# Performance work log

Hardware: AMD Instinct MI355X
Metric: run time of the kernel (lower is better)

Reference implementation:

```python
import math
import jax, jax.numpy as jnp
from jax import lax

D_MODEL = 2048
BATCH = 4
SEQ = 4096
DEPTH = 4

N_MEM = 256
N_MIXERS = 3
BRANCH_WIDTH = D_MODEL
MEM_HEADS = 4
MEM_HEAD_DIM = 128
MEM_WIDTH = MEM_HEADS * MEM_HEAD_DIM
MIX_WIDTH = BRANCH_WIDTH - MEM_WIDTH

SWA_HEAD_DIM = 64
SWA_Q_HEADS = MIX_WIDTH // SWA_HEAD_DIM
SWA_KV_HEADS = SWA_Q_HEADS // 8
SWA_WINDOW = 128

MOBA_HEAD_DIM = 128
MOBA_HEADS = MIX_WIDTH // MOBA_HEAD_DIM
MOBA_BLOCK = 256
MOBA_TOPK = 3
MOBA_Q_CHUNK = 32

RET_HEADS = 6
RET_V_DIM = MIX_WIDTH // RET_HEADS
RET_QK_DIM = RET_V_DIM // 2
RET_CHUNK = 128
RET_THETA = 10000.0

ROPE_THETA = 500000.0
ROPE_FRACTION = 4
EPS = 1e-6

IN_COLS = (
    SWA_Q_HEADS * SWA_HEAD_DIM + 2 * SWA_KV_HEADS * SWA_HEAD_DIM + MEM_WIDTH + BRANCH_WIDTH,
    3 * MIX_WIDTH + MEM_WIDTH + BRANCH_WIDTH,
    2 * RET_HEADS * RET_QK_DIM + RET_HEADS * RET_V_DIM + MEM_WIDTH + BRANCH_WIDTH,
)


F32 = jnp.float32


def rmsnorm(x, g):
    xf = x.astype(F32)
    y = xf * lax.rsqrt(jnp.mean(xf * xf, axis=-1, keepdims=True) + EPS)
    return (y * g.astype(F32)).astype(x.dtype)


def rope_angles(positions, rot_dim, theta):
    inv = theta ** (-jnp.arange(0, rot_dim, 2, dtype=F32) / rot_dim)
    ang = positions.astype(F32)[..., None] * inv
    return jnp.cos(ang)[:, :, None, :], jnp.sin(ang)[:, :, None, :]


def apply_rope(x, cos, sin):
    r = 2 * cos.shape[-1]
    xf = x[..., :r].astype(F32)
    x1, x2 = xf[..., : r // 2], xf[..., r // 2:]
    rot = jnp.concatenate([x1 * cos - x2 * sin, x2 * cos + x1 * sin], axis=-1).astype(x.dtype)
    return jnp.concatenate([rot, x[..., r:]], axis=-1)


def swa_sink_attention(q, k, v, sinks):
    B, S, Hq, dh = q.shape
    Hkv = k.shape[2]
    G = Hq // Hkv
    W = SWA_WINDOW
    nb = S // W
    qb = q.reshape(B, nb, W, Hkv, G, dh)

    def with_prev(t):
        tb = t.reshape(B, nb, W, Hkv, dh)
        prev = jnp.pad(tb, ((0, 0), (1, 0), (0, 0), (0, 0), (0, 0)))[:, :-1]
        return jnp.concatenate([prev, tb], axis=2)

    kb, vb = with_prev(k), with_prev(v)
    s = jnp.einsum('bnqhgd,bnkhd->bnhgqk', qb, kb, preferred_element_type=F32) * (dh ** -0.5)
    qi = jnp.arange(W)[:, None] + W
    ki = jnp.arange(2 * W)[None, :]
    blk = jnp.arange(nb)[:, None, None]
    valid = (ki <= qi) & (ki > qi - W) & ((blk > 0) | (ki >= W))
    s = jnp.where(valid[None, :, None, None], s, -jnp.inf)
    sink = sinks.astype(F32).reshape(1, 1, Hkv, G, 1, 1)
    m = jnp.maximum(jnp.max(s, axis=-1, keepdims=True), sink)
    p = jnp.exp(s - m)
    p = p / (jnp.sum(p, axis=-1, keepdims=True) + jnp.exp(sink - m))
    o = jnp.einsum('bnhgqk,bnkhd->bnqhgd', p.astype(v.dtype), vb)
    return o.reshape(B, S, Hq * dh)


def moba_attention(q, k, v):
    B, S, H, dh = q.shape
    L = MOBA_BLOCK
    C = MOBA_Q_CHUNK
    Sp = -(-S // L) * L
    nblk = Sp // L
    pad = ((0, 0), (0, Sp - S), (0, 0), (0, 0))
    qh = jnp.pad(q, pad).transpose(0, 2, 1, 3)
    kb = jnp.pad(k, pad).transpose(0, 2, 1, 3).reshape(B, H, nblk, L, dh)
    vb = jnp.pad(v, pad).transpose(0, 2, 1, 3).reshape(B, H, nblk, L, dh)
    scale = dh ** -0.5
    q_blk = jnp.arange(Sp) // L
    n_sel = min(MOBA_TOPK, nblk - 1)
    if n_sel > 0:
        kmean = jnp.mean(kb.astype(F32), axis=3)
        gate = jnp.einsum('bhsd,bhnd->bhsn', qh.astype(F32), kmean)
        past = jnp.arange(nblk)[None, :] < q_blk[:, None]
        gate = jnp.where(past, gate, -jnp.inf)
        _, sel = lax.top_k(gate, n_sel)
        sel_valid = sel < q_blk[:, None]
        bi = jnp.arange(B)[:, None, None, None]
        hi = jnp.arange(H)[None, :, None, None]

    def chunk_fn(c):
        start = c * C
        qc = lax.dynamic_slice_in_dim(qh, start, C, axis=2)
        own = start // L
        k_own = lax.dynamic_index_in_dim(kb, own, axis=2, keepdims=False)
        v_own = lax.dynamic_index_in_dim(vb, own, axis=2, keepdims=False)
        pos = start + jnp.arange(C)
        own_mask = (own * L + jnp.arange(L))[None, :] <= pos[:, None]
        s_own = jnp.einsum('bhqd,bhkd->bhqk', qc, k_own, preferred_element_type=F32) * scale
        s_own = jnp.where(own_mask, s_own, -jnp.inf)
        if n_sel > 0:
            sel_c = lax.dynamic_slice_in_dim(sel, start, C, axis=2)
            val_c = lax.dynamic_slice_in_dim(sel_valid, start, C, axis=2)
            k_sel = kb[bi, hi, sel_c]
            v_sel = vb[bi, hi, sel_c]
            s_sel = jnp.einsum('bhqd,bhqnkd->bhqnk', qc, k_sel, preferred_element_type=F32) * scale
            s_sel = jnp.where(val_c[..., None], s_sel, -jnp.inf).reshape(B, H, C, n_sel * L)
            p = jax.nn.softmax(jnp.concatenate([s_sel, s_own], axis=-1), axis=-1).astype(v.dtype)
            p_sel = p[..., : n_sel * L].reshape(B, H, C, n_sel, L)
            o = (jnp.einsum('bhqnk,bhqnkd->bhqd', p_sel, v_sel)
                 + jnp.einsum('bhqk,bhkd->bhqd', p[..., n_sel * L:], v_own))
        else:
            p = jax.nn.softmax(s_own, axis=-1).astype(v.dtype)
            o = jnp.einsum('bhqk,bhkd->bhqd', p, v_own)
        return o

    out = lax.map(chunk_fn, jnp.arange(Sp // C))
    out = out.transpose(1, 0, 3, 2, 4).reshape(B, Sp, H * dh)
    return out[:, :S]


def retention(q, k, v):
    B, S, H, dk = q.shape
    dv = v.shape[-1]
    T = RET_CHUNK
    nc = S // T
    log_g = jnp.log1p(-jnp.exp(jnp.linspace(math.log(1.0 / 32), math.log(1.0 / 512), H, dtype=F32)))
    k = k * (dk ** -0.5)
    qc = q.reshape(B, nc, T, H, dk)
    kc = k.reshape(B, nc, T, H, dk)
    vc = v.reshape(B, nc, T, H, dv)
    i = jnp.arange(T, dtype=F32)
    diff = i[:, None] - i[None, :]
    decay = jnp.where(diff >= 0, jnp.exp(jnp.maximum(diff, 0.0)[None] * log_g[:, None, None]), 0.0)
    s = jnp.einsum('bnqhd,bnkhd->bnhqk', qc, kc, preferred_element_type=F32) * decay[None, None]
    inner = jnp.einsum('bnhqk,bnkhe->bnqhe', s.astype(v.dtype), vc).astype(F32)
    zeta = jnp.exp((T - 1 - i)[:, None] * log_g[None, :])
    kv = jnp.einsum('bnkhd,bnkhe->bnhde', kc.astype(F32) * zeta[:, :, None], vc.astype(F32))
    g_chunk = jnp.exp(T * log_g)[None, :, None, None]

    def step(R, kv_n):
        return g_chunk * R + kv_n, R

    _, R_prev = lax.scan(step, jnp.zeros((B, H, dk, dv), F32), kv.transpose(1, 0, 2, 3, 4))
    xi = jnp.exp((i + 1)[:, None] * log_g[None, :])
    cross = jnp.einsum('bnqhd,nbhde->bnqhe', qc.astype(F32) * xi[:, :, None], R_prev)
    o = inner + cross
    o = o * lax.rsqrt(jnp.mean(o * o, axis=-1, keepdims=True) + EPS)
    return o.reshape(B, S, H * dv).astype(v.dtype)


def memory_attention(qm, mem_k, mem_v):
    B, S, Hm, dm = qm.shape
    s = jnp.einsum('bshd,bnhd->bhsn', qm, mem_k, preferred_element_type=F32) * (dm ** -0.5)
    p = jax.nn.softmax(s, axis=-1).astype(mem_v.dtype)
    return jnp.einsum('bhsn,bnhd->bshd', p, mem_v).reshape(B, S, Hm * dm)


def hybrid_layer(x, mixer_id, g, w_in, w_out, sinks, rope_a, rope_b, rope_c, mem_k, mem_v):
    B, S, _ = x.shape
    h = rmsnorm(x, g)
    proj = h @ w_in
    n_mix = w_in.shape[1] - MEM_WIDTH - BRANCH_WIDTH
    mix_in = proj[..., :n_mix]
    qm = proj[..., n_mix:n_mix + MEM_WIDTH].reshape(B, S, MEM_HEADS, MEM_HEAD_DIM)
    z = proj[..., n_mix + MEM_WIDTH:]
    if mixer_id == 0:
        nq = SWA_Q_HEADS * SWA_HEAD_DIM
        nkv = SWA_KV_HEADS * SWA_HEAD_DIM
        q = mix_in[..., :nq].reshape(B, S, SWA_Q_HEADS, SWA_HEAD_DIM)
        k = mix_in[..., nq:nq + nkv].reshape(B, S, SWA_KV_HEADS, SWA_HEAD_DIM)
        v = mix_in[..., nq + nkv:].reshape(B, S, SWA_KV_HEADS, SWA_HEAD_DIM)
        q, k = apply_rope(q, *rope_a), apply_rope(k, *rope_a)
        mix_out = swa_sink_attention(q, k, v, sinks)
    elif mixer_id == 1:
        q, k, v = [t.reshape(B, S, MOBA_HEADS, MOBA_HEAD_DIM) for t in jnp.split(mix_in, 3, axis=-1)]
        q, k = apply_rope(q, *rope_b), apply_rope(k, *rope_b)
        mix_out = moba_attention(q, k, v)
    else:
        nqk = RET_HEADS * RET_QK_DIM
        q = mix_in[..., :nqk].reshape(B, S, RET_HEADS, RET_QK_DIM)
        k = mix_in[..., nqk:2 * nqk].reshape(B, S, RET_HEADS, RET_QK_DIM)
        v = mix_in[..., 2 * nqk:].reshape(B, S, RET_HEADS, RET_V_DIM)
        q, k = apply_rope(q, *rope_c), apply_rope(k, *rope_c)
        mix_out = retention(q, k, v)
    mem_out = memory_attention(qm, mem_k, mem_v)
    y = jnp.concatenate([mix_out, mem_out], axis=-1) * jax.nn.silu(z)
    return x + y @ w_out


def setup_inputs(seed: int = 0) -> dict:
    key = jax.random.key(seed)
    keys = jax.random.split(key, 4 + 4 * DEPTH + 1)
    out = {}
    out['x'] = jax.random.normal(keys[0], (BATCH, SEQ, D_MODEL), F32)
    out['mem'] = jax.random.normal(keys[1], (BATCH, N_MEM, D_MODEL), F32)
    out['positions'] = jnp.broadcast_to(jnp.arange(SEQ, dtype=jnp.int32), (BATCH, SEQ))
    out['mem_norm'] = 1.0 + 0.02 * jax.random.normal(keys[2], (D_MODEL,), F32)
    out['w_mem_kv'] = jax.random.normal(keys[3], (D_MODEL, 2 * MEM_WIDTH), F32) * D_MODEL ** -0.5
    for i in range(DEPTH):
        kg, ki, ks, ko = keys[4 + 4 * i: 8 + 4 * i]
        mid = i % N_MIXERS
        out[f'norm_{i}'] = 1.0 + 0.02 * jax.random.normal(kg, (D_MODEL,), F32)
        out[f'w_in_{i}'] = jax.random.normal(ki, (D_MODEL, IN_COLS[mid]), F32) * D_MODEL ** -0.5
        if mid == 0:
            out[f'sinks_{i}'] = jax.random.normal(ks, (SWA_Q_HEADS,), F32)
        out[f'w_out_{i}'] = jax.random.normal(ko, (BRANCH_WIDTH, D_MODEL), F32) * (0.5 * BRANCH_WIDTH ** -0.5)
    out['final_norm'] = 1.0 + 0.02 * jax.random.normal(keys[-1], (D_MODEL,), F32)
    return out


def reference(x, mem, positions, mem_norm, w_mem_kv,
              norm_0, w_in_0, sinks_0, w_out_0,
              norm_1, w_in_1, w_out_1,
              norm_2, w_in_2, w_out_2,
              norm_3, w_in_3, sinks_3, w_out_3,
              final_norm):
    B = x.shape[0]
    layers = [(norm_0, w_in_0, w_out_0, sinks_0),
              (norm_1, w_in_1, w_out_1, None),
              (norm_2, w_in_2, w_out_2, None),
              (norm_3, w_in_3, w_out_3, sinks_3)]
    mkv = rmsnorm(mem, mem_norm) @ w_mem_kv
    mem_k = mkv[..., :MEM_WIDTH].reshape(B, N_MEM, MEM_HEADS, MEM_HEAD_DIM)
    mem_v = mkv[..., MEM_WIDTH:].reshape(B, N_MEM, MEM_HEADS, MEM_HEAD_DIM)
    rope_a = rope_angles(positions, SWA_HEAD_DIM // ROPE_FRACTION, ROPE_THETA)
    rope_b = rope_angles(positions, MOBA_HEAD_DIM // ROPE_FRACTION, ROPE_THETA)
    rope_c = rope_angles(positions, RET_QK_DIM, RET_THETA)
    h = x
    for i in range(DEPTH):
        g, w_in, w_out, sinks = layers[i]
        h = hybrid_layer(h, i % N_MIXERS, g, w_in, w_out, sinks, rope_a, rope_b, rope_c, mem_k, mem_v)
    return rmsnorm(h, final_norm)
```

## Files before the change

kernel.hip:

```cpp
#include <hip/hip_runtime.h>
#include <hip/hip_cooperative_groups.h>
#include <cstdio>
#include <cstdint>
namespace cg = cooperative_groups;
#define GAS __attribute__((address_space(1)))
namespace pg8 {
#define PG8_LAS __attribute__((address_space(3)))
typedef unsigned short bf16_t;
typedef short bf16x8 __attribute__((ext_vector_type(8)));
typedef float f32x4 __attribute__((ext_vector_type(4)));
typedef unsigned u32x4 __attribute__((ext_vector_type(4)));
constexpr int BM = 256, BK = 64, HALF = 128, HTB = HALF * BK * 2  , STAGE_BYTES = 8 * HTB, NXCD = 8, WGM = 8;

__host__ __device__ __forceinline__ int lds_byte(int r, int c) { const int st = (r >> 4) * 2 + (c >> 5), rr = r & 15, cc = c & 31, ob = rr * 64 + cc * 2; return st * 1024 + (ob ^ (((ob >> 9) & 1) << 5)); }
__host__ __device__ __forceinline__ void stage_rc(int b, int& R, int& C) { const int st = b / 1024, sb = b % 1024, swz = sb ^ (((sb >> 9) & 1) << 5); R = (st >> 1) * 16 + swz / 64; C = (st & 1) * 32 + (swz % 64) / 2; }
__host__ __device__ __forceinline__ int perm32(int rho) { const int n = rho >> 4, i = rho & 15; return 8 * (i >> 2) + 4 * n + (i & 3); }

struct Unit { int pm, pn; };
struct Gemm { const bf16_t* A; const bf16_t* Bt; int lda, K; };

struct StaticOrder {
    int nM, nN, nwg, G, c;
    __host__ __device__ void init(int M, int N, int G_, int c_) { nM = M / BM; nN = N / BM; nwg = nM * nN; G = G_; c = c_; }
    __host__ __device__ bool next(int i, Unit& u) const {
        const long L = (long)i * G + c; if (L >= nwg || c < 0) return false;
        int wgid = (int)L; { const int q = nwg / NXCD, r = nwg % NXCD, xcd = wgid % NXCD, off = wgid / NXCD; wgid = (xcd < r ? xcd * (q + 1) : r * (q + 1) + (xcd - r) * q) + off; }
        const int nig = WGM * nN, gid = wgid / nig, fm = gid * WGM, gsz = (nM - fm) < WGM ? (nM - fm) : WGM;
        u.pm = fm + ((wgid % nig) % gsz); u.pn = (wgid % nig) / gsz; return true;
    }
    __device__ __forceinline__ void a_ready(const Unit&) const {}
    __device__ __forceinline__ void done(const Unit&) const {}
};

__device__ __forceinline__ unsigned cvt_pk_bf16(float lo, float hi) { unsigned r; asm volatile("v_cvt_pk_bf16_f32 %0, %1, %2" : "=v"(r) : "v"(lo), "v"(hi)); return r; }
constexpr int NB = 4, SEQ = 4096, DMODEL = 2048, MTOK = NB * SEQ, NMEMTOK = 256, LDP = 7168;
constexpr float EPSN = 1e-6f;
__host__ __device__ constexpr int nc_of(int mid)   { return mid == 0 ? 4480 : (mid == 1 ? 7168 : 5632); }
__host__ __device__ constexpr int npad_of(int mid) { return mid == 0 ? 4608 : (mid == 1 ? 7168 : 5632); }
__host__ __device__ constexpr int nmix_of(int mid) { return mid == 0 ? 1920 : (mid == 1 ? 4608 : 3072); }

struct GDesc { int dst0, dst1, rope, rstr; float scale; };
__device__ __forceinline__ GDesc gdesc(int mid, int j0) {
    GDesc d; d.dst0 = j0; d.dst1 = j0 + 4; d.rope = -1; d.rstr = 0; d.scale = 1.f;
    const float L2E = 1.4426950408889634f, R128 = 0.08838834764831845f;
    if (mid == 0) {
        if (j0 >= 4480) { d.dst0 = -1; return d; }
        if (j0 < 1728) { const int hb = j0 & ~63, lg = (j0 & 63) >> 3;
            if (lg < 2) { d.dst0 = hb + 4 * lg; d.dst1 = hb + 8 + 4 * lg; d.rope = 4 * lg; d.rstr = 16; }
            if (j0 < 1536) d.scale = 0.125f * L2E; }
        else if (j0 >= 1920 && j0 < 2432) d.scale = R128 * L2E;
    } else if (mid == 1) {
        if (j0 < 3072) { const int hb = j0 & ~127, lg = (j0 & 127) >> 3;
            if (lg < 4) { d.dst0 = hb + 4 * lg; d.dst1 = hb + 16 + 4 * lg; d.rope = MTOK * 16 + 4 * lg; d.rstr = 32; }
            if (j0 < 1536) d.scale = R128 * L2E; }
        else if (j0 >= 4608 && j0 < 5120) d.scale = R128 * L2E;
    } else if (mid == 2) {
        if (j0 < 1536) { const int hb = j0 & ~127, lg = (j0 & 127) >> 3;
            d.dst0 = hb + 4 * lg; d.dst1 = hb + 64 + 4 * lg; d.rope = MTOK * 48 + 4 * lg; d.rstr = 128;
            if (j0 >= 768) d.scale = R128; }
        else if (j0 >= 3072 && j0 < 3584) d.scale = R128 * L2E;
    }
    return d;
}
__device__ __forceinline__ int src_col(int mid, int j) { const GDesc d = gdesc(mid, j & ~7); if (d.dst0 < 0) return -1; return (j & 4) ? d.dst1 + (j & 3) : d.dst0 + (j & 3); }

typedef unsigned u32x2 __attribute__((ext_vector_type(2)));
struct EpiIn {
    static constexpr bool PERM = true, AFTER_DRAIN = false;
    bf16_t* O; int ldc, mid; const float* rss; const float* rope0;
    __device__ __forceinline__ void operator()(const f32x4 (&acc)[2][2][4][2], const Unit& u, int wr, int wc, int fr, int fq) const {
        const int row0 = u.pm * BM + wr * 64 + fr;
        GDesc d[2];
#pragma unroll
        for (int bj = 0; bj < 2; ++bj) d[bj] = gdesc(mid, u.pn * BM + bj * HALF + wc * 32 + 8 * fq);
#pragma unroll
        for (int ai = 0; ai < 2; ++ai)
#pragma unroll
            for (int m = 0; m < 4; ++m) {
                const int r = row0 + ai * HALF + m * 16;
                const float s = __builtin_amdgcn_rsqf(*((const GAS float*)rss + r) * (1.0f / DMODEL) + EPSN);
                bf16_t* rowp = O + (size_t)r * ldc;
#pragma unroll
                for (int bj = 0; bj < 2; ++bj) {
                    if (d[bj].dst0 < 0) continue;
                    const float sc = s * d[bj].scale;
                    f32x4 v0 = acc[ai][bj][m][0] * sc, v1 = acc[ai][bj][m][1] * sc;
                    if (d[bj].rope >= 0) {
                        const float* t = rope0 + d[bj].rope + (size_t)r * d[bj].rstr; const int F = d[bj].rstr >> 1;
                        const f32x4 c = *(const GAS f32x4*)t, sn = *(const GAS f32x4*)(t + F);
                        const f32x4 n0 = v0 * c - v1 * sn, n1 = v1 * c + v0 * sn; v0 = n0; v1 = n1;
                    }
                    u32x2 w0, w1; w0.x = cvt_pk_bf16(v0[0], v0[1]); w0.y = cvt_pk_bf16(v0[2], v0[3]); w1.x = cvt_pk_bf16(v1[0], v1[1]); w1.y = cvt_pk_bf16(v1[2], v1[3]);
                    if (d[bj].dst1 == d[bj].dst0 + 4) { u32x4 w; w.x = w0.x; w.y = w0.y; w.z = w1.x; w.w = w1.y; *(GAS u32x4*)(rowp + d[bj].dst0) = w; }
                    else { *(GAS u32x2*)(rowp + d[bj].dst0) = w0; *(GAS u32x2*)(rowp + d[bj].dst1) = w1; }
                }
            }
    }
};
struct EpiOut {
    static constexpr bool PERM = true, AFTER_DRAIN = false;
    const float* basef; float* out; bf16_t* hb; float* rssn; int mode;
    __device__ __forceinline__ void operator()(const f32x4 (&acc)[2][2][4][2], const Unit& u, int wr, int wc, int fr, int fq) const {
        const int row0 = u.pm * BM + wr * 64 + fr, col0 = u.pn * BM + wc * 32 + 8 * fq;
#pragma unroll
        for (int ai = 0; ai < 2; ++ai)
#pragma unroll
            for (int m = 0; m < 4; ++m) {
                const int r = row0 + ai * HALF + m * 16; float ss = 0.f;
#pragma unroll
                for (int bj = 0; bj < 2; ++bj) {
                    const size_t off = (size_t)r * DMODEL + col0 + bj * HALF;
                    f32x4 b0, b1;
                    if (mode == 0) { b0 = *(const GAS f32x4*)(basef + off); b1 = *(const GAS f32x4*)(basef + off + 4); }
                    else { const u32x4 hw = *(const GAS u32x4*)(hb + off);
                        b0 = (f32x4){__builtin_bit_cast(float, hw.x << 16), __builtin_bit_cast(float, hw.x & 0xffff0000u), __builtin_bit_cast(float, hw.y << 16), __builtin_bit_cast(float, hw.y & 0xffff0000u)};
                        b1 = (f32x4){__builtin_bit_cast(float, hw.z << 16), __builtin_bit_cast(float, hw.z & 0xffff0000u), __builtin_bit_cast(float, hw.w << 16), __builtin_bit_cast(float, hw.w & 0xffff0000u)}; }
                    const f32x4 v0 = acc[ai][bj][m][0] + b0, v1 = acc[ai][bj][m][1] + b1;
                    if (mode == 2) { *(GAS f32x4*)(out + off) = v0; *(GAS f32x4*)(out + off + 4) = v1; }
                    else { u32x4 w; w.x = cvt_pk_bf16(v0[0], v0[1]); w.y = cvt_pk_bf16(v0[2], v0[3]); w.z = cvt_pk_bf16(v1[0], v1[1]); w.w = cvt_pk_bf16(v1[2], v1[3]);
                        *(GAS u32x4*)(hb + off) = w; }
                    ss += (v0[0] * v0[0] + v0[1] * v0[1]) + (v0[2] * v0[2] + v0[3] * v0[3]) + (v1[0] * v1[0] + v1[1] * v1[1]) + (v1[2] * v1[2] + v1[3] * v1[3]);
                }
                ss += __shfl_xor(ss, 16); ss += __shfl_xor(ss, 32);
                if (fq == 0) (void)__hip_atomic_fetch_add((GAS float*)(rssn + r), ss, __ATOMIC_RELAXED, __HIP_MEMORY_SCOPE_AGENT);
                if (m & 1) asm volatile("" ::: "memory");
            }
    }
};

template <class Epi, class Sched, bool ALIGN_EPI = false, bool SP2 = false>
__device__ __forceinline__ void gemm_phase(PG8_LAS unsigned char* lds, const Gemm g, const Sched& S, const Epi& E) {
    int tid_ = threadIdx.x; asm volatile("" : "+v"(tid_));
    const int tid = tid_, wid = __builtin_amdgcn_readfirstlane(tid >> 6), lane = tid & 63, wr = wid >> 2, wc = wid & 3, fr = lane & 15, fq = lane >> 4;
    const int K = g.K, nt = K / BK;
    unsigned voffA[2], voffB[2];
#pragma unroll
    for (int i = 0; i < 2; ++i) { int R, C; stage_rc(tid * 16 + i * 8192, R, C); const int Rb = Epi::PERM ? ((R & ~31) + perm32(R & 31)) : R;
        voffA[i] = (unsigned)(R * g.lda + C) * 2u; voffB[i] = (unsigned)(Rb * K + C) * 2u; }
    const size_t kstep = (size_t)(BK * 2);
    const size_t hstepA = (size_t)HALF * g.lda * 2, hstepB = (size_t)HALF * K * 2;
    const size_t tstepA = 2 * hstepA, tstepB = 2 * hstepB;
    const unsigned ldsw = (unsigned)wid * 1024u;
    const int aoff = lds_byte(wr * 64 + fr, fq * 8), boff = lds_byte(wc * 32 + fr, fq * 8);
#define PG8_SA(b, h) (((b) * 2 + (h)) * HTB)
#define PG8_SB(b, h) ((4 + (b) * 2 + (h)) * HTB)
#define PG8_STAGE(bufoff, gbase, voff) do { _Pragma("unroll") for (int _i = 0; _i < 2; ++_i) \
        __builtin_amdgcn_global_load_lds((const unsigned*)((const char*)(gbase) + (voff)[_i]), (PG8_LAS unsigned*)(lds + (bufoff) + ldsw + _i * 8192), 16, 0, 0); } while (0)
#define PG8_LDA(dst, b, h) do { _Pragma("unroll") for (int m = 0; m < 4; ++m) _Pragma("unroll") for (int k = 0; k < 2; ++k) dst[m][k] = *(const PG8_LAS bf16x8*)(lds + PG8_SA(b, h) + aoff + m * 2048 + k * 1024); } while (0)
#define PG8_LDB(dst, b, h) do { _Pragma("unroll") for (int n = 0; n < 2; ++n) _Pragma("unroll") for (int k = 0; k < 2; ++k) dst[n][k] = *(const PG8_LAS bf16x8*)(lds + PG8_SB(b, h) + boff + n * 2048 + k * 1024); } while (0)
#define PG8_MMA(ai, bj, At, Bt) do { __builtin_amdgcn_s_setprio(1); _Pragma("unroll") for (int m = 0; m < 4; ++m) _Pragma("unroll") for (int n = 0; n < 2; ++n) _Pragma("unroll") for (int k = 0; k < 2; ++k) \
        acc[ai][bj][m][n] = __builtin_amdgcn_mfma_f32_16x16x32_bf16(Bt[n][k], At[m][k], acc[ai][bj][m][n], 0, 0, 0); __builtin_amdgcn_s_setprio(0); } while (0)
#define PG8_WAIT_V(n) asm volatile("s_waitcnt vmcnt(" #n ")" ::: "memory")
#define PG8_WAIT_L(n) asm volatile("s_waitcnt lgkmcnt(" #n ")" ::: "memory")
#define PG8_BAR __builtin_amdgcn_s_barrier()
#define PG8_SCHED __builtin_amdgcn_sched_barrier(0)
    Unit cur, nxt; int ui = 0;
    if (!S.next(0, cur)) return;
    f32x4 acc[2][2][4][2];
#pragma unroll
    for (int a = 0; a < 2; ++a)
#pragma unroll
        for (int b = 0; b < 2; ++b)
#pragma unroll
            for (int m = 0; m < 4; ++m)
#pragma unroll
                for (int n = 0; n < 2; ++n) acc[a][b][m][n] = (f32x4){0.f, 0.f, 0.f, 0.f};
    bf16x8 At[4][2], B0[2][2], B1[2][2];
    const char* cA = (const char*)g.A + (size_t)cur.pm * tstepA; const char* cB = (const char*)g.Bt + (size_t)cur.pn * tstepB;
    S.a_ready(cur);
    if constexpr (SP2) {
        PG8_STAGE(PG8_SB(0, 0), cB, voffB); PG8_STAGE(PG8_SB(0, 1), cB + hstepB, voffB); PG8_STAGE(PG8_SA(0, 0), cA, voffA); PG8_STAGE(PG8_SA(0, 1), cA + hstepA, voffA);
        if (wr == 1) PG8_BAR;
        PG8_WAIT_V(2); PG8_BAR;
        PG8_STAGE(PG8_SB(1, 0), cB + kstep, voffB); PG8_STAGE(PG8_SA(1, 0), cA + kstep, voffA); PG8_STAGE(PG8_SB(1, 1), cB + hstepB + kstep, voffB);
        PG8_WAIT_V(6); PG8_BAR;
    } else {
        PG8_STAGE(PG8_SB(0, 0), cB, voffB); PG8_STAGE(PG8_SA(0, 0), cA, voffA); PG8_STAGE(PG8_SB(0, 1), cB + hstepB, voffB); PG8_STAGE(PG8_SA(0, 1), cA + hstepA, voffA);
        if (wr == 1) PG8_BAR;
        PG8_WAIT_V(4); PG8_BAR;
        PG8_STAGE(PG8_SB(1, 0), cB + kstep, voffB); PG8_STAGE(PG8_SA(1, 0), cA + kstep, voffA); PG8_STAGE(PG8_SB(1, 1), cB + hstepB + kstep, voffB);
        PG8_WAIT_V(6); PG8_BAR;
    }
    for (;;) {
        const bool has_next = S.next(ui + 1, nxt);
        const char* nA = has_next ? (const char*)g.A + (size_t)nxt.pm * tstepA : cA; const char* nB = has_next ? (const char*)g.Bt + (size_t)nxt.pn * tstepB : cB;
        for (int t = 0; t < nt; t += 2) {
            const bool last = (t == nt - 2);
            const char* a1 = cA + (size_t)(t + 1) * kstep;
            const char* a2 = last ? nA : cA + (size_t)(t + 2) * kstep; const char* b2 = last ? nB : cB + (size_t)(t + 2) * kstep;
            const char* a3 = a2 + kstep; const char* b3 = b2 + kstep;
            if (last && has_next) S.a_ready(nxt);
            if constexpr (SP2) {
            PG8_LDB(B0, 0, 0); PG8_LDB(B1, 0, 1); PG8_SCHED; PG8_LDA(At, 0, 0); PG8_STAGE(PG8_SA(1, 1), a1 + hstepA, voffA);
            PG8_WAIT_V(8); PG8_WAIT_L(0); PG8_BAR; PG8_MMA(0, 0, At, B0); PG8_MMA(0, 1, At, B1); PG8_BAR; PG8_SCHED;
            PG8_LDA(At, 0, 1); PG8_STAGE(PG8_SB(0, 0), b2, voffB); PG8_STAGE(PG8_SB(0, 1), b2 + hstepB, voffB); PG8_STAGE(PG8_SA(0, 0), a2, voffA);
            PG8_WAIT_V(8); PG8_WAIT_L(0); PG8_BAR; PG8_MMA(1, 0, At, B0); PG8_MMA(1, 1, At, B1); PG8_BAR; PG8_SCHED;
            PG8_LDB(B0, 1, 0); PG8_LDB(B1, 1, 1); PG8_SCHED; PG8_LDA(At, 1, 0); PG8_STAGE(PG8_SA(0, 1), a2 + hstepA, voffA);
            PG8_WAIT_V(8); PG8_WAIT_L(0); PG8_BAR; PG8_MMA(0, 0, At, B0); PG8_MMA(0, 1, At, B1); PG8_BAR; PG8_SCHED;
            PG8_LDA(At, 1, 1); PG8_STAGE(PG8_SB(1, 0), b3, voffB); PG8_STAGE(PG8_SB(1, 1), b3 + hstepB, voffB); PG8_STAGE(PG8_SA(1, 0), a3, voffA);
            PG8_WAIT_V(8); PG8_WAIT_L(0); PG8_BAR; PG8_MMA(1, 0, At, B0); PG8_MMA(1, 1, At, B1); PG8_BAR; PG8_SCHED;
            } else {
            PG8_LDB(B0, 0, 0); PG8_SCHED; PG8_LDA(At, 0, 0); PG8_STAGE(PG8_SA(1, 1), a1 + hstepA, voffA);
            PG8_WAIT_L(8); PG8_BAR; PG8_WAIT_L(0); PG8_MMA(0, 0, At, B0); PG8_BAR; PG8_SCHED;
            PG8_LDB(B1, 0, 1); PG8_STAGE(PG8_SB(0, 0), b2, voffB);
            PG8_BAR; PG8_WAIT_L(0); PG8_MMA(0, 1, At, B1); PG8_BAR;
            PG8_LDA(At, 0, 1); PG8_STAGE(PG8_SA(0, 0), a2, voffA);
            PG8_BAR; PG8_WAIT_L(0); PG8_MMA(1, 0, At, B0); PG8_BAR; PG8_SCHED;
            PG8_STAGE(PG8_SB(0, 1), b2 + hstepB, voffB);
            PG8_WAIT_V(6); PG8_BAR; PG8_MMA(1, 1, At, B1); PG8_BAR;
            PG8_LDB(B0, 1, 0); PG8_SCHED; PG8_LDA(At, 1, 0); PG8_STAGE(PG8_SA(0, 1), a2 + hstepA, voffA);
            PG8_WAIT_L(8); PG8_BAR; PG8_WAIT_L(0); PG8_MMA(0, 0, At, B0); PG8_BAR; PG8_SCHED;
            PG8_LDB(B1, 1, 1); PG8_STAGE(PG8_SB(1, 0), b3, voffB);
            PG8_BAR; PG8_WAIT_L(0); PG8_MMA(0, 1, At, B1); PG8_BAR;
            PG8_LDA(At, 1, 1); PG8_STAGE(PG8_SA(1, 0), a3, voffA);
            PG8_BAR; PG8_WAIT_L(0); PG8_MMA(1, 0, At, B0); PG8_BAR; PG8_SCHED;
            PG8_STAGE(PG8_SB(1, 1), b3 + hstepB, voffB);
            PG8_WAIT_V(6); PG8_BAR; PG8_MMA(1, 1, At, B1); PG8_BAR;
            }
        }
        if constexpr (ALIGN_EPI) { if (wr == 0) PG8_BAR; }
        if constexpr (!Epi::AFTER_DRAIN) { E(acc, cur, wr, wc, fr, fq); S.done(cur); }
        if (!has_next) break;
#pragma unroll
        for (int a = 0; a < 2; ++a)
#pragma unroll
            for (int b = 0; b < 2; ++b)
#pragma unroll
                for (int m = 0; m < 4; ++m)
#pragma unroll
                    for (int n = 0; n < 2; ++n) acc[a][b][m][n] = (f32x4){0.f, 0.f, 0.f, 0.f};
        cur = nxt; cA = nA; cB = nB; ++ui;
        if constexpr (ALIGN_EPI) { if (wr == 1) PG8_BAR; }
    }
    PG8_WAIT_V(0);
    if constexpr (!ALIGN_EPI) { if (wr == 0) PG8_BAR; }
    PG8_BAR;
    if constexpr (Epi::AFTER_DRAIN) { E.fused(acc, cur, wr, wc, fr, fq, lds, wid, lane); S.done(cur); }
#undef PG8_SA
#undef PG8_SB
#undef PG8_STAGE
#undef PG8_LDA
#undef PG8_LDB
#undef PG8_MMA
#undef PG8_WAIT_V
#undef PG8_WAIT_L
#undef PG8_BAR
#undef PG8_SCHED
}
}
// ... 395 lines not shown
            O[eb] = __builtin_amdgcn_mfma_f32_16x16x32_bf16(a, Qf[k], O[eb], 0, 0, 0);
        }
    const float xi = fexp2((float)(tq + 1) * lg);
    float ss = 0.f;
#pragma unroll
    for (int eb = 0; eb < 16; ++eb) { O[eb] = O[eb] * xi; ss += (O[eb][0] * O[eb][0] + O[eb][1] * O[eb][1]) + (O[eb][2] * O[eb][2] + O[eb][3] * O[eb][3]); }
    ss += __shfl_xor(ss, 16); ss += __shfl_xor(ss, 32);
    const float rstd = __builtin_amdgcn_rsqf(ss * (1.0f / 256.0f) + EPSN);
    bf16_t* zp = proj + (size_t)qrow * LDP + 3584 + h * 256 + 4 * g;
#pragma unroll
    for (int eb = 0; eb < 16; ++eb) {
        const u32x2 z = *(const GAS u32x2*)(zp + 16 * eb);
        const f32x4 o = O[eb] * rstd;
        u32x2 w; w.x = cvt_pk_bf16(silu_mul(o[0], bflo(z.x)), silu_mul(o[1], bfhi(z.x))); w.y = cvt_pk_bf16(silu_mul(o[2], bflo(z.y)), silu_mul(o[3], bfhi(z.y)));
        if (!dry) *(GAS u32x2*)(zp + 16 * eb) = w;
    }
    __syncthreads();
}

#define XB_TMO      128
#define XB_XCNT(j)  (256  + 64 * (j))
#define XB_XSUB(j)  (1280 + 64 * (j))
#define XB_XGEN(j)  (2304 + 64 * (j))
#define XB_TOP      3328
#define XB_TOPGEN   3392
#define XCD_BAR_WORDS 3456
#define XB_SPIN_CAP (1u << 18)

__device__ __forceinline__ unsigned xb_ld(unsigned* p)              { return __hip_atomic_load(p, __ATOMIC_RELAXED, __HIP_MEMORY_SCOPE_AGENT); }
__device__ __forceinline__ unsigned xb_add(unsigned* p, unsigned v) { return __hip_atomic_fetch_add(p, v, __ATOMIC_RELAXED, __HIP_MEMORY_SCOPE_AGENT); }
__device__ __forceinline__ unsigned xb_xcc_id() { return (unsigned)__builtin_amdgcn_s_getreg((3 << 11) | 20) & 0xFu; }
#define XB_SPIN(cond, bar) do { unsigned _sp = 0; while (cond) { __builtin_amdgcn_s_sleep(1); \
    if ((++_sp & 255u) == 0u) { if (xb_ld(&(bar)[XB_TMO])) break; if (_sp > XB_SPIN_CAP) { atomicAdd(&(bar)[XB_TMO], 1u); break; } } } } while (0)

struct XcdBarrier {
    unsigned* bar; unsigned x;
    volatile LAS unsigned* st;
};

__device__ __forceinline__ XcdBarrier xcd_barrier_post(unsigned* bar, volatile LAS unsigned* st) {
    XcdBarrier b; b.bar = bar; b.x = xb_xcc_id(); b.st = st;
    if (threadIdx.x == 0) (void)xb_add(&bar[XB_XCNT(b.x)], 1u);
    return b;
}
__device__ __forceinline__ void xcd_barrier_complete(unsigned* bar, unsigned x, unsigned& nloc, unsigned& nx) {
    const unsigned G = gridDim.x * gridDim.y * gridDim.z;
    unsigned sum, cnt, mine, sp = 0u;
    for (;;) {
        sum = 0u; cnt = 0u; mine = 0u;
#pragma unroll
        for (unsigned j = 0; j < 16; ++j) { const unsigned c = xb_ld(&bar[XB_XCNT(j)]); sum += c; cnt += (c > 0u) ? 1u : 0u; mine = (j == x) ? c : mine; }
        if (sum == G) break;
        __builtin_amdgcn_s_sleep(1);
        if ((++sp & 255u) == 0u) { if (xb_ld(&bar[XB_TMO])) break; if (sp > XB_SPIN_CAP) { atomicAdd(&bar[XB_TMO], 1u); break; } }
    }
    nloc = mine > 0u ? mine : 1u; nx = cnt > 0u ? cnt : 1u;
}

__device__ __forceinline__ void xcd_barrier(const XcdBarrier& b) {
    asm volatile("s_waitcnt vmcnt(0)" ::: "memory");
    __syncthreads();
    if (threadIdx.x == 0) {
        unsigned* bar = b.bar;
        __builtin_amdgcn_s_waitcnt(0);
        unsigned nloc = b.st[0], nx = b.st[1];
        if (nloc == 0u) { xcd_barrier_complete(bar, b.x, nloc, nx); b.st[0] = nloc; b.st[1] = nx; }
        const unsigned old = xb_add(&bar[XB_XSUB(b.x)], 1u);
        const unsigned gen = old / nloc;
        if (old + 1u == (gen + 1u) * nloc) {
            __builtin_amdgcn_fence(__ATOMIC_RELEASE, "agent");
            asm volatile("s_waitcnt vmcnt(0)" ::: "memory");
            const unsigned og = xb_add(&bar[XB_TOP], 1u);
            const unsigned tg = og / nx;
            if (og + 1u == (tg + 1u) * nx) xb_add(&bar[XB_TOPGEN], 1u);
            else XB_SPIN(xb_ld(&bar[XB_TOPGEN]) == tg, bar);
            __builtin_amdgcn_fence(__ATOMIC_ACQUIRE, "agent");
            xb_add(&bar[XB_XGEN(b.x)], 1u);
            asm volatile("s_waitcnt vmcnt(0)" ::: "memory");
        } else {
            XB_SPIN(xb_ld(&bar[XB_XGEN(b.x)]) == gen, bar);
            __builtin_amdgcn_fence(__ATOMIC_ACQUIRE, "agent");
            asm volatile("s_waitcnt vmcnt(0)" ::: "memory");
        }
    }
    __syncthreads();
}


#define CONV_WEIGHTS(MASK, worker, nworkers) do { \
        int lane_ = lane, wid_ = wid; asm volatile("" : "+v"(lane_)); asm volatile("" : "+s"(wid_)); LAS float* scr_ = (LAS float*)(lds + wid_ * 16640); \
        int total_ = 0; \
        _Pragma("unroll 1") for (int mi_ = 0; mi_ < 9; ++mi_) if (((MASK) >> mi_) & 1u) total_ += 32 * (mi_ < 4 ? pg8::npad_of(mi_ == 3 ? 0 : mi_) / 64 : (mi_ < 8 ? 32 : 16)); \
        for (int it_ = (worker); it_ < total_; it_ += (nworkers)) { \
            int r_ = it_; \
            _Pragma("unroll 1") for (int mi = 0; mi < 9; ++mi) { \
                if (!(((MASK) >> mi) & 1u)) continue; \
                const float* W; int N, mid_, nblk; const float* gv; bf16_t* WT; \
                if (mi < 4) { const int l_ = mi; mid_ = l_ == 3 ? 0 : l_; N = pg8::nc_of(mid_); nblk = pg8::npad_of(mid_) / 64; \
                    W = args.in[l_ == 0 ? 6 : l_ == 1 ? 10 : l_ == 2 ? 13 : 16]; gv = args.in[l_ == 0 ? 5 : l_ == 1 ? 9 : l_ == 2 ? 12 : 15]; \
                    WT = (bf16_t*)(ws + (l_ == 0 ? WS_WIN0 : l_ == 1 ? WS_WIN1 : l_ == 2 ? WS_WIN2 : WS_WIN3)); } \
                else if (mi < 8) { const int l_ = mi - 4; mid_ = -1; N = 2048; nblk = 32; W = args.in[l_ == 0 ? 8 : l_ == 1 ? 11 : l_ == 2 ? 14 : 18]; gv = nullptr; WT = woutT + (size_t)l_ * 2048 * 2048; } \
                else { mid_ = -1; N = 1024; nblk = 16; W = args.in[4]; gv = args.in[3]; WT = wmemT; } \
                const int cnt_ = 32 * nblk; \
                if (r_ < cnt_) { transpose_item(W, N, mid_, gv, WT, nblk, r_, lane_, scr_); break; } \
                r_ -= cnt_; \
            } \
        } } while (0)

struct Args { const float* in[20]; float* out; unsigned char* ws; };

__device__ __forceinline__ int fetch_unit(unsigned* ctr, volatile LAS unsigned* slot, int tid) {
    if (tid == 0) *slot = atomicAdd(ctr, 1u);
    __syncthreads();
    const unsigned v = *slot;
    __syncthreads();
    return __builtin_amdgcn_readfirstlane((int)v);
}

__global__ void __launch_bounds__(NTHREADS, 2) trunk_fwd(Args args) {
    extern __shared__ __attribute__((aligned(16))) unsigned char lds_raw[];
    cg::grid_group grid = cg::this_grid();
    LAS unsigned char* lds = (LAS unsigned char*)lds_raw;
    volatile LAS unsigned* misc = (volatile LAS unsigned*)(lds + LDS_MISC);
    const int tid = threadIdx.x, lane = tid & 63, wid = __builtin_amdgcn_readfirstlane(tid >> 6);
    const int G = gridDim.x, bx = blockIdx.x;
#define WS_PTRS() unsigned char* ws = args.ws; asm volatile("" : "+s"(ws)); \
    unsigned* ctl = (unsigned*)(ws + WS_CTL); bf16_t* hb = (bf16_t*)(ws + WS_HB); bf16_t* proj = (bf16_t*)(ws + WS_PROJ); \
    bf16_t* memb = (bf16_t*)(ws + WS_MEMB); bf16_t* mkv = (bf16_t*)(ws + WS_MKV); float* rss = (float*)(ws + WS_RSS); float* rssm = (float*)(ws + WS_RSSM); \
    float* ropeA = (float*)(ws + WS_ROPEA); float* ropeB = (float*)(ws + WS_ROPEB); float* ropeC = (float*)(ws + WS_ROPEC); \
    float* kmean = (float*)(ws + WS_KMEAN); bf16_t* rprev = (bf16_t*)(ws + WS_RPREV); bf16_t* woutT = (bf16_t*)(ws + WS_WOUT); bf16_t* wmemT = (bf16_t*)(ws + WS_WMEM); \
    (void)ctl; (void)hb; (void)proj; (void)memb; (void)mkv; (void)rss; (void)rssm; (void)ropeA; (void)ropeB; (void)ropeC; (void)kmean; (void)rprev; (void)woutT; (void)wmemT
#ifndef REP_P0
#define REP_P0 1
#endif
    for (int rep0 = 0; rep0 < REP_P0; ++rep0) {
        if (rep0) grid.sync();
        WS_PTRS(); const float* x = args.in[0];
        const int gw = bx * NWAVES + wid, NGW = G * NWAVES;
        LAS float* scr = (LAS float*)(lds + wid * 16640);
        if (G == 256) CONV_WEIGHTS(0x111u, gw, NGW); else CONV_WEIGHTS(0x1FFu, gw, NGW);
        for (int m = gw; m < MTOK; m += NGW) row_to_bf16(x + (size_t)m * DMODEL, hb + (size_t)m * DMODEL, rss + m, lane);
        for (int m = gw; m < NB * NMEMTOK; m += NGW) row_to_bf16(args.in[1] + (size_t)m * DMODEL, memb + (size_t)m * DMODEL, rssm + m, lane);
        const int* positions = (const int*)args.in[2];
        const int gt = bx * NTHREADS + tid, NGT = G * NTHREADS;
        for (int i = gt; i < MTOK * 88; i += NGT) {
            const int tok = i / 88, f = i % 88;
            float* tb; int F, fl;
            if (f < 8) { tb = ropeA; F = 8; fl = f; } else if (f < 24) { tb = ropeB; F = 16; fl = f - 8; } else { tb = ropeC; F = 64; fl = f - 24; }
            const double rev = (double)positions[tok] * INVF[f] * 0.15915494309189535;
            const float fr = (float)(rev - __builtin_rint(rev));
            *((GAS float*)tb + (size_t)tok * 2 * F + fl) = __builtin_amdgcn_cosf(fr); *((GAS float*)tb + (size_t)tok * 2 * F + F + fl) = __builtin_amdgcn_sinf(fr);
        }
        for (int i = gt; i < 4 * MTOK; i += NGT) *((GAS float*)rss + MTOK + i) = 0.f;
        if (bx == 0) for (int i = tid; i < 1024 + XCD_BAR_WORDS; i += NTHREADS) ctl[i] = 0u;
    }
    grid.sync();
    if (tid < 2) misc[8 + tid] = 0u;
    __syncthreads();
    XcdBarrier xbar;
    { unsigned char* ws0 = args.ws; xbar = xcd_barrier_post((unsigned*)(ws0 + WS_CTL) + 1024, misc + 8); }
#define GRID_SYNC() xcd_barrier(xbar)

    const float L2E = 1.4426950408889634f;
#pragma unroll 1
    for (int l = 0; l < 4; ++l) {
        const int mid = (l == 3) ? 0 : l;
        const int nmix = pg8::nmix_of(mid), zoff = nmix + 512;
#pragma unroll 1
#ifndef REP_P1
#define REP_P1 1
#endif
        for (int rep1 = 0; rep1 < REP_P1; ++rep1)
        for (int pass = 0; pass < (l == 0 ? 2 : 1); ++pass) {
            WS_PTRS();
            pg8::Gemm g; pg8::StaticOrder S; pg8::EpiIn E;
            if (pass == 0) {
                g.A = hb; g.Bt = (const bf16_t*)(ws + (l == 0 ? WS_WIN0 : l == 1 ? WS_WIN1 : l == 2 ? WS_WIN2 : WS_WIN3)); g.lda = DMODEL; g.K = DMODEL;
                S.init(MTOK, pg8::npad_of(mid), G, bx);
                E.O = proj; E.ldc = LDP; E.mid = mid; E.rss = rss + (size_t)l * MTOK;
            } else {
                g.A = memb; g.Bt = wmemT; g.lda = DMODEL; g.K = DMODEL;
                S.init(NB * NMEMTOK, 1024, 1 << 20, bx - (G == 256 ? 240 : 0));
                E.O = mkv; E.ldc = 1024; E.mid = 3; E.rss = rssm;
            }
            E.rope0 = ropeA;

#ifndef SK_P1
pg8::gemm_phase<pg8::EpiIn, pg8::StaticOrder, true, true>(lds, g, S, E);
#endif

            __syncthreads();
        }
        if (l == 0 && G == 256 && bx >= 128 && bx < 240) {
            WS_PTRS();
            CONV_WEIGHTS(0x066u, (bx - 128) * NWAVES + wid, 112 * NWAVES);
        } else if (l == 2 && G == 256 && bx >= 128) {
            WS_PTRS();
            CONV_WEIGHTS(0x088u, (bx - 128) * NWAVES + wid, 128 * NWAVES);
        }
        GRID_SYNC();

        const int nsub = (mid == 0) ? 1 : 2;
#pragma unroll 1
        for (int sub = 0; sub < nsub; ++sub) {
            int nA, nMem;
            if (mid == 0) { nA = 1536; nMem = 256; } else if (sub == 0) { nA = (mid == 1) ? 768 : 192; nMem = 256; } else { nA = (mid == 1) ? 96 : 768; nMem = 0; }
#ifndef REP_P2
#define REP_P2 1
#endif
#ifndef REP_MID
#define REP_MID mid
#endif
            const int nrep = (mid == (REP_MID)) ? REP_P2 : 1;
            for (int rep = 0; rep < nrep; ++rep) {
            const bool dry = rep < nrep - 1;
            WS_PTRS();
            unsigned* ctr = ctl + (l * 2 + sub) + 16 * rep;
            if (mid == 1 && sub == 1) ctr = ctl + 128 + 64 * (bx & 7) + 16 * rep;
            int u = fetch_unit(ctr, misc, tid);
            if (mid == 0) {
                while (u < nA) {
                    const int hp = u & 3, n = (u >> 2) & 31, r = u >> 7, kvh = r % 3, b = r / 3;
                    const int head = kvh * 8 + hp * 2 + (wid >> 2);
                    const float sink = args.in[l == 0 ? 7 : 17][head] * L2E;
#ifndef SK_SWA
                    attn_unit<64, MODE_SWA>(lds, tid, wid, lane, proj + head * 64, b * SEQ + n * 128 + (wid & 3) * 32, proj + 1536 + kvh * 64, proj + 1728 + kvh * 64, LDP,
                                            n == 0 ? 2 : 4, b * SEQ + n * 128 - (n ? 128 : 0), 0, sink, 1.f, 0u, 0u, proj + zoff + head * 64, dry);
#endif
                    u = fetch_unit(ctr, misc, tid);
                }
            } else if (mid == 1 && sub == 0) {
                while (u < nA) {
#ifndef SK_KMEAN
                    kmean_unit(lds, tid, proj, kmean, u);
#endif
                    u = fetch_unit(ctr, misc, tid);
                }
            } else if (mid == 1) {
                while (u < nA) {
                    const int qb = 15 - u / 6, bh = (bx & 7) + 8 * (u % 6), b = bh / 12, h = bh % 12;
#ifndef SK_MOBA
                    moba_gate(lds, tid, proj, kmean, b, h, qb);
                    volatile LAS unsigned* selm = (volatile LAS unsigned*)(lds + LDS_MISC - 2048);
                    const unsigned s0 = selm[wid * 32 + (lane & 15)], s1 = selm[wid * 32 + 16 + (lane & 15)];
                    __syncthreads();
                    attn_unit<128, MODE_MOBA>(lds, tid, wid, lane, proj + h * 128, b * SEQ + qb * 256 + wid * 32, proj + 1536 + h * 128, proj + 3072 + h * 128, LDP,
                                              4 + 4 * qb, b * SEQ + qb * 256, b * SEQ, -1e30f, 0.f, s0, s1, proj + zoff + h * 128, dry);
#endif
                    u = fetch_unit(ctr, misc, tid);
                }
            } else if (sub == 0) {
                while (u < nA) {
#ifndef SK_SCAN
                    ret_scan_item(lds, tid, wid, lane, proj, rprev, u);
#endif
                    u = fetch_unit(ctr, misc, tid);
                }
            } else {
                while (u < nA) {
#ifndef SK_ROUT
                    ret_out_unit(lds, tid, wid, lane, proj, rprev, u, dry);
#endif
                    u = fetch_unit(ctr, misc, tid);
                }
            }
            while (u < nA + nMem) {
                const int v = u - nA, hm = v & 3, qt = (v >> 2) & 15, b = v >> 6;
#ifndef SK_MEM
                attn_unit<128, MODE_MEM>(lds, tid, wid, lane, proj + nmix + hm * 128, b * SEQ + qt * 256 + wid * 32, mkv + hm * 128, mkv + 512 + hm * 128, 1024,
                                         4, b * NMEMTOK, 0, -1e30f, 0.f, 0u, 0u, proj + zoff + 1536 + hm * 128, dry);
#endif
                u = fetch_unit(ctr, misc, tid);
            }
            GRID_SYNC();
            }
        }

        {
            WS_PTRS(); const float* x = args.in[0]; float* out = args.out;
            pg8::Gemm g; g.A = proj + zoff; g.Bt = woutT + (size_t)l * 2048 * 2048; g.lda = LDP; g.K = DMODEL;
            pg8::StaticOrder S; S.init(MTOK, DMODEL, G, bx);
            pg8::EpiOut E; E.basef = x; E.out = out; E.hb = hb; E.rssn = rss + (size_t)(l + 1) * MTOK; E.mode = (l == 0) ? 0 : (l == 3 ? 2 : 1);

#ifndef SK_P3
pg8::gemm_phase<pg8::EpiOut, pg8::StaticOrder, true, true>(lds, g, S, E);
#endif

            __syncthreads();
        }
        GRID_SYNC();
    }

#ifdef EXTRA_SYNCS
    for (int i = 0; i < EXTRA_SYNCS; ++i) GRID_SYNC();
#endif
    {
        const int gw = bx * NWAVES + wid, NGW = G * NWAVES;
        WS_PTRS(); float* out = args.out;
        int lane_f = lane; asm volatile("" : "+v"(lane_f));
        const float* gf = args.in[19];
        for (int m = gw; m < MTOK; m += NGW) {
            const float s = __builtin_amdgcn_rsqf(*((const GAS float*)rss + 4 * MTOK + m) * (1.0f / DMODEL) + EPSN);
            f32x4* xr = (f32x4*)(out + (size_t)m * DMODEL) + lane_f; const f32x4* gr = (const f32x4*)gf + lane_f;
#pragma unroll
            for (int j = 0; j < 8; ++j) { const f32x4 v = xr[64 * j]; xr[64 * j] = v * s * gr[64 * j]; }
        }
    }
}

extern "C" void kernel_launch(void* const* d_in, const int* in_sizes, int n_in, void* d_out, int out_size, void* d_ws, size_t ws_size, hipStream_t stream) {
    static int grid = 0;
    if (grid == 0) {
        if (n_in != 20 || out_size != MTOK * DMODEL || ws_size < WS_END) { fprintf(stderr, "kernel_launch: unexpected shapes (n_in %d, out %d, ws %zu, need %zu)\n", n_in, out_size, ws_size, (size_t)WS_END); grid = -1; return; }
        int dev = 0, cus = 0, per_cu = 0;
        hipGetDevice(&dev); hipDeviceGetAttribute(&cus, hipDeviceAttributeMultiprocessorCount, dev);
        hipFuncSetAttribute((const void*)trunk_fwd, hipFuncAttributeMaxDynamicSharedMemorySize, LDS_BYTES);
        if (hipOccupancyMaxActiveBlocksPerMultiprocessor(&per_cu, (const void*)trunk_fwd, NTHREADS, LDS_BYTES) != hipSuccess || per_cu < 1) { fprintf(stderr, "kernel_launch: occupancy query gave %d\n", per_cu); per_cu = 1; }
        (void)hipGetLastError();
        grid = cus;
        if (grid != 256) fprintf(stderr, "kernel_launch: note: %d CUs\n", grid);
    }
    if (grid < 0) return;
    Args a{};
    for (int i = 0; i < 20; ++i) a.in[i] = (const float*)d_in[i];
    a.out = (float*)d_out; a.ws = (unsigned char*)d_ws;
    void* kargs[] = {&a};
    hipError_t e = hipLaunchCooperativeKernel((const void*)trunk_fwd, dim3(grid), dim3(NTHREADS), kargs, LDS_BYTES, stream);
    if (e != hipSuccess) fprintf(stderr, "cooperative launch failed: %s (grid %d)\n", hipGetErrorString(e), grid);
}
```

Measured before the change: 2.888 ms.

## Fuse MoBA block key-mean into input-projection epilogue via atomics

Instead of a separate kmean pass (its own sub-phase plus grid barrier) for the MoBA layer, the input GEMM epilogue now accumulates column sums of the key tiles, reduces them across lanes with shuffles, and atomically adds the scaled sums into a kmean buffer that is zeroed at startup. This removes one sub-phase and one grid-wide sync in layer B. The memory cross-attention units for that layer move into the same per-XCD work queue as the MoBA units. The cost is extra f32 atomics and register pressure in the GEMM epilogue, and the key sums are taken from f32 values before bf16 rounding, which may differ slightly from the old means.

```diff
diff --git a/kernel.hip b/kernel.hip
--- a/kernel.hip
+++ b/kernel.hip
@@ -67,9 +67,15 @@
 typedef unsigned u32x2 __attribute__((ext_vector_type(2)));
 struct EpiIn {
     static constexpr bool PERM = true, AFTER_DRAIN = false;
-    bf16_t* O; int ldc, mid; const float* rss; const float* rope0;
+    bf16_t* O; int ldc, mid; const float* rss; const float* rope0; float* kmean;
     __device__ __forceinline__ void operator()(const f32x4 (&acc)[2][2][4][2], const Unit& u, int wr, int wc, int fr, int fq) const {
         const int row0 = u.pm * BM + wr * 64 + fr;
+        const bool ksum = (mid == 1) && (u.pn >= 6) && (u.pn < 12);
+        float cs[2][8];
+#pragma unroll
+        for (int bj = 0; bj < 2; ++bj)
+#pragma unroll
+            for (int e = 0; e < 8; ++e) cs[bj][e] = 0.f;
         GDesc d[2];
 #pragma unroll
         for (int bj = 0; bj < 2; ++bj) d[bj] = gdesc(mid, u.pn * BM + bj * HALF + wc * 32 + 8 * fq);
@@ -90,11 +96,27 @@
                         const f32x4 c = *(const GAS f32x4*)t, sn = *(const GAS f32x4*)(t + F);
                         const f32x4 n0 = v0 * c - v1 * sn, n1 = v1 * c + v0 * sn; v0 = n0; v1 = n1;
                     }
+                    if (ksum) {
+#pragma unroll
+                        for (int e = 0; e < 4; ++e) { cs[bj][e] += v0[e]; cs[bj][4 + e] += v1[e]; }
+                    }
                     u32x2 w0, w1; w0.x = cvt_pk_bf16(v0[0], v0[1]); w0.y = cvt_pk_bf16(v0[2], v0[3]); w1.x = cvt_pk_bf16(v1[0], v1[1]); w1.y = cvt_pk_bf16(v1[2], v1[3]);
                     if (d[bj].dst1 == d[bj].dst0 + 4) { u32x4 w; w.x = w0.x; w.y = w0.y; w.z = w1.x; w.w = w1.y; *(GAS u32x4*)(rowp + d[bj].dst0) = w; }
                     else { *(GAS u32x2*)(rowp + d[bj].dst0) = w0; *(GAS u32x2*)(rowp + d[bj].dst1) = w1; }
                 }
             }
+        if (ksum) {
+            float* kb = kmean + (size_t)((u.pm >> 4) * 12 * 16 + (u.pm & 15)) * 128;
+#pragma unroll
+            for (int bj = 0; bj < 2; ++bj)
+#pragma unroll
+                for (int e = 0; e < 8; ++e) {
+                    float v = cs[bj][e];
+                    v += __shfl_xor(v, 1); v += __shfl_xor(v, 2); v += __shfl_xor(v, 4); v += __shfl_xor(v, 8);
+                    const int col = ((e < 4) ? d[bj].dst0 + e : d[bj].dst1 + e - 4) - 1536, h = col >> 7, dd = col & 127;
+                    if (fr == 0) (void)__hip_atomic_fetch_add((GAS float*)(kb + (size_t)h * 16 * 128 + dd), v * (1.0f / 256.0f), __ATOMIC_RELAXED, __HIP_MEMORY_SCOPE_AGENT);
+                }
+        }
     }
 };
 struct EpiOut {
@@ -796,6 +818,7 @@
             *((GAS float*)tb + (size_t)tok * 2 * F + fl) = __builtin_amdgcn_cosf(fr); *((GAS float*)tb + (size_t)tok * 2 * F + F + fl) = __builtin_amdgcn_sinf(fr);
         }
         for (int i = gt; i < 4 * MTOK; i += NGT) *((GAS float*)rss + MTOK + i) = 0.f;
+        for (int i = gt; i < 4 * 12 * 16 * 128; i += NGT) *((GAS float*)kmean + i) = 0.f;
         if (bx == 0) for (int i = tid; i < 1024 + XCD_BAR_WORDS; i += NTHREADS) ctl[i] = 0u;
     }
     grid.sync();
@@ -821,11 +844,11 @@
             if (pass == 0) {
                 g.A = hb; g.Bt = (const bf16_t*)(ws + (l == 0 ? WS_WIN0 : l == 1 ? WS_WIN1 : l == 2 ? WS_WIN2 : WS_WIN3)); g.lda = DMODEL; g.K = DMODEL;
                 S.init(MTOK, pg8::npad_of(mid), G, bx);
-                E.O = proj; E.ldc = LDP; E.mid = mid; E.rss = rss + (size_t)l * MTOK;
+                E.O = proj; E.ldc = LDP; E.mid = mid; E.rss = rss + (size_t)l * MTOK; E.kmean = kmean;
             } else {
                 g.A = memb; g.Bt = wmemT; g.lda = DMODEL; g.K = DMODEL;
                 S.init(NB * NMEMTOK, 1024, 1 << 20, bx - (G == 256 ? 240 : 0));
-                E.O = mkv; E.ldc = 1024; E.mid = 3; E.rss = rssm;
+                E.O = mkv; E.ldc = 1024; E.mid = 3; E.rss = rssm; E.kmean = kmean;
             }
             E.rope0 = ropeA;
 
@@ -844,11 +867,11 @@
         }
         GRID_SYNC();
 
-        const int nsub = (mid == 0) ? 1 : 2;
+        const int nsub = (mid == 2) ? 2 : 1;
 #pragma unroll 1
         for (int sub = 0; sub < nsub; ++sub) {
             int nA, nMem;
-            if (mid == 0) { nA = 1536; nMem = 256; } else if (sub == 0) { nA = (mid == 1) ? 768 : 192; nMem = 256; } else { nA = (mid == 1) ? 96 : 768; nMem = 0; }
+            if (mid == 0) { nA = 1536; nMem = 256; } else if (mid == 1) { nA = 96; nMem = 32; } else if (sub == 0) { nA = 192; nMem = 256; } else { nA = 768; nMem = 0; }
 #ifndef REP_P2
 #define REP_P2 1
 #endif
@@ -860,7 +883,7 @@
             const bool dry = rep < nrep - 1;
             WS_PTRS();
             unsigned* ctr = ctl + (l * 2 + sub) + 16 * rep;
-            if (mid == 1 && sub == 1) ctr = ctl + 128 + 64 * (bx & 7) + 16 * rep;
+            if (mid == 1) ctr = ctl + 128 + 64 * (bx & 7) + 16 * rep;
             int u = fetch_unit(ctr, misc, tid);
             if (mid == 0) {
                 while (u < nA) {
@@ -870,13 +893,6 @@
 #ifndef SK_SWA
                     attn_unit<64, MODE_SWA>(lds, tid, wid, lane, proj + head * 64, b * SEQ + n * 128 + (wid & 3) * 32, proj + 1536 + kvh * 64, proj + 1728 + kvh * 64, LDP,
                                             n == 0 ? 2 : 4, b * SEQ + n * 128 - (n ? 128 : 0), 0, sink, 1.f, 0u, 0u, proj + zoff + head * 64, dry);
-#endif
-                    u = fetch_unit(ctr, misc, tid);
-                }
-            } else if (mid == 1 && sub == 0) {
-                while (u < nA) {
-#ifndef SK_KMEAN
-                    kmean_unit(lds, tid, proj, kmean, u);
 #endif
                     u = fetch_unit(ctr, misc, tid);
                 }
@@ -909,7 +925,7 @@
                 }
             }
             while (u < nA + nMem) {
-                const int v = u - nA, hm = v & 3, qt = (v >> 2) & 15, b = v >> 6;
+                const int v = (mid == 1) ? (bx & 7) + 8 * (u - nA) : (u - nA), hm = v & 3, qt = (v >> 2) & 15, b = v >> 6;
 #ifndef SK_MEM
                 attn_unit<128, MODE_MEM>(lds, tid, wid, lane, proj + nmix + hm * 128, b * SEQ + qt * 256 + wid * 32, mkv + hm * 128, mkv + 512 + hm * 128, 1024,
                                          4, b * NMEMTOK, 0, -1e30f, 0.f, 0u, 0u, proj + zoff + 1536 + hm * 128, dry);
```

Result: no change. 2.886 ms (-0.1%).
